# Performance work log

Hardware: AMD Instinct MI355X
Metric: run time of the kernel (lower is better)

## Reference

```python
import jax, jax.numpy as jnp
from jax import lax
import numpy as np

D_MODEL = 2048
BATCH = 4
SEQ = 4096
DEPTH = 1

HEAD_DIM = 128
Q_BLOCK = 128
A_Q_HEADS = 8
A_KV_HEADS = 2
A_REP = A_Q_HEADS // A_KV_HEADS
ROPE_THETA = 10000.0
ROPE_AXIS_DIM = HEAD_DIM // 2
GRID_W = 64
B_WINDOWS = (128, 512, 2048)
B_DILATIONS = (1, 4, 16)
B_GROUPS = 3
B_HEADS_PER_GROUP = 4
B_HEADS = B_GROUPS * B_HEADS_PER_GROUP
B_SIDE = B_WINDOWS[0] // (2 * B_DILATIONS[0])
A_Q_W = A_Q_HEADS * HEAD_DIM
A_KV_W = A_KV_HEADS * HEAD_DIM
B_W = B_HEADS * HEAD_DIM
IN_WIDTHS = (A_Q_W, A_KV_W, A_KV_W, B_W, B_W, B_W, D_MODEL, D_MODEL)
IN_TOTAL = A_Q_W + 2 * A_KV_W + 3 * B_W + 2 * D_MODEL
A_OUT_W = A_Q_W
B_OUT_W = B_HEADS_PER_GROUP * HEAD_DIM
FFN_HIDDEN = -(-8 * D_MODEL // (3 * 256)) * 256
ALPHA = (2.0 * DEPTH) ** 0.25
BETA = (8.0 * DEPTH) ** -0.25
RMS_EPS = 1e-6
LN_EPS = 1e-5


def _layer_norm(x, g, b):
    x32 = x.astype(jnp.float32)
    mu = jnp.mean(x32, axis=-1, keepdims=True)
    var = jnp.mean(jnp.square(x32 - mu), axis=-1, keepdims=True)
    y = (x32 - mu) * lax.rsqrt(var + LN_EPS) * g.astype(jnp.float32) + b.astype(jnp.float32)
    return y.astype(x.dtype)


def _rms_norm(x, g):
    x32 = x.astype(jnp.float32)
    y = x32 * lax.rsqrt(jnp.mean(jnp.square(x32), axis=-1, keepdims=True) + RMS_EPS)
    return (y * g.astype(jnp.float32)).astype(x.dtype)


def _axial_rope_tables(seq_len):
    rows = seq_len // GRID_W
    row_id = jnp.broadcast_to(jnp.arange(rows)[:, None], (rows, GRID_W)).reshape(-1)
    col_id = jnp.broadcast_to(jnp.arange(GRID_W)[None, :], (rows, GRID_W)).reshape(-1)
    n_freq = ROPE_AXIS_DIM // 2
    freqs = ROPE_THETA ** (-jnp.arange(n_freq, dtype=jnp.float32) / n_freq)
    ang_r = row_id.astype(jnp.float32)[:, None] * freqs[None, :]
    ang_c = col_id.astype(jnp.float32)[:, None] * freqs[None, :]
    return (jnp.cos(ang_r), jnp.sin(ang_r), jnp.cos(ang_c), jnp.sin(ang_c))


def _rotate_half(xh, cos, sin):
    x1, x2 = jnp.split(xh, 2, axis=-1)
    c = cos[None, :, None, :]
    s = sin[None, :, None, :]
    return jnp.concatenate([x1 * c - x2 * s, x2 * c + x1 * s], axis=-1)


def _apply_axial_rope(x, tabs):
    cos_r, sin_r, cos_c, sin_c = tabs
    xr = _rotate_half(x[..., :ROPE_AXIS_DIM], cos_r, sin_r)
    xc = _rotate_half(x[..., ROPE_AXIS_DIM:], cos_c, sin_c)
    return jnp.concatenate([xr, xc], axis=-1).astype(x.dtype)


def _gqa_blocks(q, k, v):
    bsz, seq_len = q.shape[0], q.shape[1]
    nb = seq_len // Q_BLOCK
    qb = q.reshape(bsz, nb, Q_BLOCK, A_KV_HEADS, A_REP, HEAD_DIM).swapaxes(0, 1)

    def one_block(qblk):
        s = jnp.einsum('bqgrd,bkgd->bgrqk', qblk, k, preferred_element_type=jnp.float32)
        p = jax.nn.softmax(s, axis=-1)
        return jnp.einsum('bgrqk,bkgd->bqgrd', p.astype(v.dtype), v)

    o = lax.map(one_block, qb)
    return o.swapaxes(0, 1).reshape(bsz, seq_len, A_OUT_W)


def _dilated_offsets():
    side = jnp.arange(-B_SIDE, B_SIDE + 1, dtype=jnp.int32)
    return jnp.stack([dil * side for dil in B_DILATIONS], axis=0)


def _alibi_slopes():
    i = jnp.arange(1, B_HEADS + 1, dtype=jnp.float32)
    return (2.0 ** (-8.0 * i / B_HEADS)).reshape(B_GROUPS, B_HEADS_PER_GROUP)


def _dilated_window_attention(q, k, v):
    bsz, seq_len = q.shape[0], q.shape[1]
    nb = seq_len // Q_BLOCK
    offs = _dilated_offsets()
    bias = -_alibi_slopes()[:, :, None] * jnp.abs(offs).astype(jnp.float32)[:, None, :]
    g_idx = jnp.arange(B_GROUPS)[None, :, None]

    def one_block(n):
        t = n * Q_BLOCK + jnp.arange(Q_BLOCK)
        pos = t[:, None, None] + offs[None, :, :]
        valid = (pos >= 0) & (pos < seq_len)
        pos_c = jnp.clip(pos, 0, seq_len - 1)
        qblk = lax.dynamic_slice_in_dim(q, n * Q_BLOCK, Q_BLOCK, axis=1)
        ks = k[:, pos_c, g_idx]
        vs = v[:, pos_c, g_idx]
        s = jnp.einsum('bqghd,bqgjhd->bqghj', qblk, ks, preferred_element_type=jnp.float32) + bias
        s = jnp.where(valid[None, :, :, None, :], s, -jnp.inf)
        lse = jax.nn.logsumexp(s, axis=-1, keepdims=True)
        p = jnp.exp(s - lse)
        o = jnp.einsum('bqghj,bqgjhd->bqghd', p.astype(v.dtype), vs)
        w = jax.nn.softmax(lse[..., 0], axis=2)
        return jnp.einsum('bqgh,bqghd->bqhd', w.astype(o.dtype), o)

    o = lax.map(one_block, jnp.arange(nb))
    return o.swapaxes(0, 1).reshape(bsz, seq_len, B_OUT_W)


def _hybrid_layer(x, w_in, b_gate, q_norm_a, k_norm_a, w_proj_a, w_proj_b, w_out,
                  ln1_g, ln1_b, w_ffn_gate, w_ffn_up, w_ffn_down, ln2_g, ln2_b, rope_tabs):
    bsz, seq_len, _ = x.shape
    scale = HEAD_DIM ** -0.5
    split_pts = [int(p) for p in np.cumsum(IN_WIDTHS)[:-1]]
    qa, ka, va, qb, kb, vb, ga, gb = jnp.split(x @ w_in, split_pts, axis=-1)
    qa = _apply_axial_rope(_rms_norm(qa.reshape(bsz, seq_len, A_Q_HEADS, HEAD_DIM), q_norm_a), rope_tabs)
    ka = _apply_axial_rope(_rms_norm(ka.reshape(bsz, seq_len, A_KV_HEADS, HEAD_DIM), k_norm_a), rope_tabs)
    va = va.reshape(bsz, seq_len, A_KV_HEADS, HEAD_DIM)
    out_a = _gqa_blocks(qa * scale, ka, va)
    shp = (bsz, seq_len, B_GROUPS, B_HEADS_PER_GROUP, HEAD_DIM)
    out_b = _dilated_window_attention(qb.reshape(shp) * scale, kb.reshape(shp), vb.reshape(shp))
    gate_a = jax.nn.sigmoid(ga + b_gate[0])
    gate_b = jax.nn.sigmoid(gb + b_gate[1])
    mixed = (gate_a * (out_a @ w_proj_a) + gate_b * (out_b @ w_proj_b)) @ w_out
    x = _layer_norm(ALPHA * x + mixed, ln1_g, ln1_b)
    h = jax.nn.silu(x @ w_ffn_gate) * (x @ w_ffn_up)
    x = _layer_norm(ALPHA * x + h @ w_ffn_down, ln2_g, ln2_b)
    return x


def setup_inputs(seed: int = 0) -> dict:
    key = jax.random.key(seed)
    ks = jax.random.split(key, 16)
    f32 = jnp.float32

    def nrm(k, shape, fan_in, s=1.0):
        return jax.random.normal(k, shape, f32) * (s * fan_in ** -0.5)

    col_scale = jnp.concatenate([jnp.full((w,), sc, f32) for w, sc in
                                 zip(IN_WIDTHS, (1.0, 1.0, BETA, 1.0, 1.0, BETA, 1.0, 1.0))])
    return {
        'x': jax.random.normal(ks[0], (BATCH, SEQ, D_MODEL), f32),
        'w_in': nrm(ks[1], (DEPTH, D_MODEL, IN_TOTAL), D_MODEL) * col_scale,
        'b_gate': 0.02 * jax.random.normal(ks[2], (DEPTH, 2, D_MODEL), f32),
        'q_norm_a': 1.0 + 0.02 * jax.random.normal(ks[3], (DEPTH, HEAD_DIM), f32),
        'k_norm_a': 1.0 + 0.02 * jax.random.normal(ks[4], (DEPTH, HEAD_DIM), f32),
        'w_proj_a': nrm(ks[5], (DEPTH, A_OUT_W, D_MODEL), A_OUT_W, BETA),
        'w_proj_b': nrm(ks[6], (DEPTH, B_OUT_W, D_MODEL), B_OUT_W, BETA),
        'w_out': nrm(ks[7], (DEPTH, D_MODEL, D_MODEL), D_MODEL, BETA),
        'ln1_g': 1.0 + 0.02 * jax.random.normal(ks[8], (DEPTH, D_MODEL), f32),
        'ln1_b': 0.02 * jax.random.normal(ks[9], (DEPTH, D_MODEL), f32),
        'w_ffn_gate': nrm(ks[10], (DEPTH, D_MODEL, FFN_HIDDEN), D_MODEL),
        'w_ffn_up': nrm(ks[11], (DEPTH, D_MODEL, FFN_HIDDEN), D_MODEL),
        'w_ffn_down': nrm(ks[12], (DEPTH, FFN_HIDDEN, D_MODEL), FFN_HIDDEN, BETA),
        'ln2_g': 1.0 + 0.02 * jax.random.normal(ks[13], (DEPTH, D_MODEL), f32),
        'ln2_b': 0.02 * jax.random.normal(ks[14], (DEPTH, D_MODEL), f32),
    }


def reference(x, w_in, b_gate, q_norm_a, k_norm_a, w_proj_a, w_proj_b, w_out,
              ln1_g, ln1_b, w_ffn_gate, w_ffn_up, w_ffn_down, ln2_g, ln2_b):
    rope_tabs = _axial_rope_tables(x.shape[1])
    for l in range(DEPTH):
        x = _hybrid_layer(x, w_in[l], b_gate[l], q_norm_a[l], k_norm_a[l], w_proj_a[l], w_proj_b[l],
                          w_out[l], ln1_g[l], ln1_b[l], w_ffn_gate[l], w_ffn_up[l], w_ffn_down[l],
                          ln2_g[l], ln2_b[l], rope_tabs)
    return x
```

## Files before the change

### kernel.hip

```cpp
#include <hip/hip_runtime.h>
#include <hip/hip_bf16.h>
#include <hip/hip_cooperative_groups.h>
#include <cstdio>
#include <cstdint>
#include <cmath>
namespace cg = cooperative_groups;
namespace pg8 {
#define PG8_LAS __attribute__((address_space(3)))
typedef unsigned short bf16_t;
typedef short bf16x8 __attribute__((ext_vector_type(8)));
typedef float f32x4 __attribute__((ext_vector_type(4)));
typedef unsigned u32x4 __attribute__((ext_vector_type(4)));
typedef int i32x4 __attribute__((ext_vector_type(4)));
typedef int i32x8 __attribute__((ext_vector_type(8)));
constexpr int BM = 256, BK = 64, HALF = 128, HTB = HALF * BK * 2  , STAGE_BYTES = 8 * HTB, NXCD = 8, WGM = 8;

__host__ __device__ __forceinline__ int lds_byte(int r, int c) { const int st = (r >> 4) * 2 + (c >> 5), rr = r & 15, cc = c & 31, ob = rr * 64 + cc * 2; return st * 1024 + (ob ^ (((ob >> 9) & 1) << 5)); }
__host__ __device__ __forceinline__ void stage_rc(int b, int& R, int& C) { const int st = b / 1024, sb = b % 1024, swz = sb ^ (((sb >> 9) & 1) << 5); R = (st >> 1) * 16 + swz / 64; C = (st & 1) * 32 + (swz % 64) / 2; }
__host__ __device__ __forceinline__ int perm32(int rho) { const int n = rho >> 4, i = rho & 15; return 8 * (i >> 2) + 4 * n + (i & 3); }

struct Unit { int pm, pn; };
struct Gemm { const bf16_t* A; const bf16_t* Bt; int M, N, K; };

struct StaticOrder {
    int nM, nN, nwg, G, c;
    __host__ __device__ void init(int M, int N, int G_, int c_) { nM = M / BM; nN = N / BM; nwg = nM * nN; G = G_; c = c_; }
    __host__ __device__ bool next(int i, Unit& u) const {
        const long L = (long)i * G + c; if (L >= nwg) return false;
        int wgid = (int)L; { const int q = nwg / NXCD, r = nwg % NXCD, xcd = wgid % NXCD, off = wgid / NXCD; wgid = (xcd < r ? xcd * (q + 1) : r * (q + 1) + (xcd - r) * q) + off; }
        const int nig = WGM * nN, gid = wgid / nig, fm = gid * WGM, gsz = (nM - fm) < WGM ? (nM - fm) : WGM;
        u.pm = fm + ((wgid % nig) % gsz); u.pn = (wgid % nig) / gsz; return true;
    }
    __device__ __forceinline__ void a_ready(const Unit&) const {}
    __device__ __forceinline__ void done(const Unit&) const {}
};

typedef float f32x2_t __attribute__((ext_vector_type(2))); typedef __bf16 bf16x2_t __attribute__((ext_vector_type(2)));
__device__ __forceinline__ unsigned cvt_pk_bf16(float lo, float hi) { f32x2_t v = {lo, hi}; bf16x2_t b = __builtin_convertvector(v, bf16x2_t); return __builtin_bit_cast(unsigned, b); }
typedef float f32x2 __attribute__((ext_vector_type(2)));
typedef unsigned u32x2 __attribute__((ext_vector_type(2)));
__device__ __forceinline__ float sigmoid_f(float x) { return __builtin_amdgcn_rcpf(1.0f + __builtin_amdgcn_exp2f(-1.4426950408889634f * x)); }
__device__ __forceinline__ float bf_lo(unsigned w) { return __uint_as_float(w << 16); }
__device__ __forceinline__ float bf_hi(unsigned w) { return __uint_as_float(w & 0xffff0000u); }

struct EpiQKVG {
    static constexpr bool PERM = true, AFTER_DRAIN = false;
    bf16_t* QKV; bf16_t* G; const float* bgate; float sc;
    __device__ __forceinline__ void operator()(const f32x4 (&acc)[2][2][4][2], const Unit& u, int wr, int wc, int fr, int fq) const {
        const int row0 = u.pm * BM + wr * 64 + fr;
        if (u.pn < 24) {
            const int col0 = u.pn * BM + wc * 32 + 8 * fq;
#pragma unroll
            for (int ai = 0; ai < 2; ++ai)
#pragma unroll
                for (int m = 0; m < 4; ++m) { bf16_t* rowp = QKV + (size_t)(row0 + ai * HALF + m * 16) * 6144 + col0;
#pragma unroll
                    for (int bj = 0; bj < 2; ++bj) { const f32x4 v0 = acc[ai][bj][m][0] * sc, v1 = acc[ai][bj][m][1] * sc;
                        u32x4 w; w.x = cvt_pk_bf16(v0[0], v0[1]); w.y = cvt_pk_bf16(v0[2], v0[3]); w.z = cvt_pk_bf16(v1[0], v1[1]); w.w = cvt_pk_bf16(v1[2], v1[3]);
                        *(u32x4*)(rowp + bj * HALF) = w; } }
        } else {
            const int col0 = (u.pn - 24) * BM + wc * 32 + 8 * fq;
            f32x4 bv[2][2];
#pragma unroll
            for (int bj = 0; bj < 2; ++bj)
#pragma unroll
                for (int n = 0; n < 2; ++n) bv[bj][n] = *(const f32x4*)(bgate + col0 + bj * HALF + 4 * n);
#pragma unroll
            for (int ai = 0; ai < 2; ++ai)
#pragma unroll
                for (int m = 0; m < 4; ++m) { bf16_t* rowp = G + (size_t)(row0 + ai * HALF + m * 16) * 4096 + col0;
#pragma unroll
                    for (int bj = 0; bj < 2; ++bj) { f32x4 v0 = acc[ai][bj][m][0] * sc + bv[bj][0], v1 = acc[ai][bj][m][1] * sc + bv[bj][1];
#pragma unroll
                        for (int e = 0; e < 4; ++e) { v0[e] = sigmoid_f(v0[e]); v1[e] = sigmoid_f(v1[e]); }
                        u32x4 w; w.x = cvt_pk_bf16(v0[0], v0[1]); w.y = cvt_pk_bf16(v0[2], v0[3]); w.z = cvt_pk_bf16(v1[0], v1[1]); w.w = cvt_pk_bf16(v1[2], v1[3]);
                        *(u32x4*)(rowp + bj * HALF) = w; } }
        }
    }
};

struct EpiGateA {
    static constexpr bool PERM = false, AFTER_DRAIN = false;
    float* T; const bf16_t* G;
    __device__ __forceinline__ void operator()(const f32x4 (&acc)[2][2][4][2], const Unit& u, int wr, int wc, int fr, int fq) const {
        const int row0 = u.pm * BM + wr * 64 + fr, col0 = u.pn * BM + wc * 32 + 4 * fq;
#pragma unroll
        for (int ai = 0; ai < 2; ++ai)
#pragma unroll
            for (int m = 0; m < 4; ++m) { const size_t r = (size_t)(row0 + ai * HALF + m * 16);
#pragma unroll
                for (int bj = 0; bj < 2; ++bj)
#pragma unroll
                    for (int n = 0; n < 2; ++n) { const int c = col0 + bj * HALF + n * 16;
                        const u32x2 g = *(const u32x2*)(G + r * 4096 + c); const f32x4 a = acc[ai][bj][m][n];
                        f32x4 o; o[0] = a[0] * bf_lo(g.x); o[1] = a[1] * bf_hi(g.x); o[2] = a[2] * bf_lo(g.y); o[3] = a[3] * bf_hi(g.y);
                        *(f32x4*)(T + r * 2048 + c) = o; }
                if (m & 1) asm volatile("" ::: "memory"); }
    }
};

struct EpiGateB {
    static constexpr bool PERM = true, AFTER_DRAIN = false;
    const float* T; const bf16_t* G; bf16_t* MP;
    __device__ __forceinline__ void operator()(const f32x4 (&acc)[2][2][4][2], const Unit& u, int wr, int wc, int fr, int fq) const {
        const int row0 = u.pm * BM + wr * 64 + fr, col0 = u.pn * BM + wc * 32 + 8 * fq;
#pragma unroll
        for (int ai = 0; ai < 2; ++ai)
#pragma unroll
            for (int m = 0; m < 4; ++m) { const size_t r = (size_t)(row0 + ai * HALF + m * 16);
#pragma unroll
                for (int bj = 0; bj < 2; ++bj) { const int c = col0 + bj * HALF;
                    const u32x4 g = *(const u32x4*)(G + r * 4096 + 2048 + c);
                    const f32x4 t0 = *(const f32x4*)(T + r * 2048 + c), t1 = *(const f32x4*)(T + r * 2048 + c + 4);
                    const f32x4 a0 = acc[ai][bj][m][0], a1 = acc[ai][bj][m][1];
                    u32x4 w;
                    w.x = cvt_pk_bf16(t0[0] + a0[0] * bf_lo(g.x), t0[1] + a0[1] * bf_hi(g.x));
                    w.y = cvt_pk_bf16(t0[2] + a0[2] * bf_lo(g.y), t0[3] + a0[3] * bf_hi(g.y));
                    w.z = cvt_pk_bf16(t1[0] + a1[0] * bf_lo(g.z), t1[1] + a1[1] * bf_hi(g.z));
                    w.w = cvt_pk_bf16(t1[2] + a1[2] * bf_lo(g.w), t1[3] + a1[3] * bf_hi(g.w));
                    *(u32x4*)(MP + r * 2048 + c) = w; }
                if (m & 1) asm volatile("" ::: "memory"); }
    }
};

struct EpiResid {
    static constexpr bool PERM = false, AFTER_DRAIN = false;
    const float* base; float* out; float alpha;
    __device__ __forceinline__ void operator()(const f32x4 (&acc)[2][2][4][2], const Unit& u, int wr, int wc, int fr, int fq) const {
        const int row0 = u.pm * BM + wr * 64 + fr, col0 = u.pn * BM + wc * 32 + 4 * fq;
#pragma unroll
        for (int ai = 0; ai < 2; ++ai)
#pragma unroll
            for (int m = 0; m < 4; ++m) { const size_t r = (size_t)(row0 + ai * HALF + m * 16);
#pragma unroll
                for (int bj = 0; bj < 2; ++bj)
#pragma unroll
                    for (int n = 0; n < 2; ++n) { const int c = col0 + bj * HALF + n * 16;
                        const f32x4 b = *(const f32x4*)(base + r * 2048 + c);
                        *(f32x4*)(out + r * 2048 + c) = b * alpha + acc[ai][bj][m][n]; }
                if (m & 1) asm volatile("" ::: "memory"); }
    }
};

struct EpiSwiGLU {
    static constexpr bool PERM = true, AFTER_DRAIN = false;
    bf16_t* H;
    __device__ __forceinline__ void operator()(const f32x4 (&acc)[2][2][4][2], const Unit& u, int wr, int wc, int fr, int fq) const {
        const int row0 = u.pm * BM + wr * 64 + fr, col0 = u.pn * HALF + wc * 32 + 8 * fq;
#pragma unroll
        for (int ai = 0; ai < 2; ++ai)
#pragma unroll
            for (int m = 0; m < 4; ++m) { bf16_t* rowp = H + (size_t)(row0 + ai * HALF + m * 16) * 5632 + col0;
                f32x4 h0, h1;
#pragma unroll
                for (int e = 0; e < 4; ++e) { const float g0 = acc[ai][0][m][0][e], g1 = acc[ai][0][m][1][e];
                    h0[e] = g0 * sigmoid_f(g0) * acc[ai][1][m][0][e]; h1[e] = g1 * sigmoid_f(g1) * acc[ai][1][m][1][e]; }
                u32x4 w; w.x = cvt_pk_bf16(h0[0], h0[1]); w.y = cvt_pk_bf16(h0[2], h0[3]); w.z = cvt_pk_bf16(h1[0], h1[1]); w.w = cvt_pk_bf16(h1[2], h1[3]);
                *(u32x4*)rowp = w; }
    }
};

template <class Epi, class Sched, bool ALIGN_EPI = false, bool SP2 = false, bool F8 = false>
// ... 187 lines not shown
    p1 = __builtin_amdgcn_mfma_f32_32x32x16_bf16(b1, qr[d0], p1, 0, 0, 0); }
}
__device__ __forceinline__ int v_st(int k, int c) { const int kk = (k & ~0xC) | ((k & 4) << 1) | ((k & 8) >> 1); return ((kk >> 3) * 4 + (c >> 5)) * 512 + ((kk & 7) * 32 + (c & 31)) * 2; }
__device__ __forceinline__ int v_rd_base(int lane) { return ((lane & 3) << 3) | (((lane >> 2) & 3) << 6) | (((lane >> 4) & 1) << 5) | (((lane >> 5) & 1) << 8); }
constexpr int v_rd_off(int d0, int ks, int half) { return d0 * 512 + ks * 4096 + half * 2048; }
template <int OFF> __device__ __forceinline__ s16x4 tr_read(int vb) {
  s16x4 r; asm volatile("ds_read_b64_tr_b16 %0, %1 offset:%2" : "=&v"(r) : "v"(vb), "i"(OFF) : "memory"); return r;
}
template <int D0> __device__ __forceinline__ void pv_one(f32x16& od, int vb, bf16x8 pa0, bf16x8 pa1, bf16x8 pa2, bf16x8 pa3) {
  const s16x4 l0 = tr_read<v_rd_off(D0, 0, 0)>(vb), h0 = tr_read<v_rd_off(D0, 0, 1)>(vb), l1 = tr_read<v_rd_off(D0, 1, 0)>(vb), h1 = tr_read<v_rd_off(D0, 1, 1)>(vb);
  const s16x4 l2 = tr_read<v_rd_off(D0, 2, 0)>(vb), h2 = tr_read<v_rd_off(D0, 2, 1)>(vb), l3 = tr_read<v_rd_off(D0, 3, 0)>(vb), h3 = tr_read<v_rd_off(D0, 3, 1)>(vb);
  asm volatile("s_waitcnt lgkmcnt(0)" ::: "memory"); SBAR();
#define PK(L, H) (bf16x8){L[0], L[1], L[2], L[3], H[0], H[1], H[2], H[3]}
  od = __builtin_amdgcn_mfma_f32_32x32x16_bf16(pa0, PK(l0, h0), od, 0, 0, 0);
  od = __builtin_amdgcn_mfma_f32_32x32x16_bf16(pa1, PK(l1, h1), od, 0, 0, 0);
  od = __builtin_amdgcn_mfma_f32_32x32x16_bf16(pa2, PK(l2, h2), od, 0, 0, 0);
  od = __builtin_amdgcn_mfma_f32_32x32x16_bf16(pa3, PK(l3, h3), od, 0, 0, 0);
#undef PK
}
__device__ __forceinline__ void pv_d0(f32x16* o, int vb, bf16x8 pa0, bf16x8 pa1, bf16x8 pa2, bf16x8 pa3) {
  pv_one<0>(o[0], vb, pa0, pa1, pa2, pa3); pv_one<1>(o[1], vb, pa0, pa1, pa2, pa3); pv_one<2>(o[2], vb, pa0, pa1, pa2, pa3); pv_one<3>(o[3], vb, pa0, pa1, pa2, pa3);
}

template <bool WIN>
__device__ __forceinline__ void attn_unit(const bf16* __restrict__ Qb, long ldq, const bf16* __restrict__ Kh, const bf16* __restrict__ Vh, long ldk,
                                          bf16* __restrict__ Ob, long ldo, int NT, char* lds, int e0, float slope2, float* __restrict__ lse_out, long ldl, const int tid) {
  const int wid = tid >> 6, lane = tid & 63, r32 = lane & 31, hi = lane >> 5;
  bf16* V_lds = (bf16*)lds; bf16* K_lds = (bf16*)(lds + 2 * SHM_V);
  float* ws = (float*)(lds + 2 * SHM_V + 2 * SHM_K) + wid * 64; float* li_l = ws; float* al_l = ws + 32;
  float m_reg = WIN ? -1e20f : -1e30f, l_reg = 0; f32x16 o[4] = {}; bf16x8 qr[8];
  const bf16* Qw = Qb + (long)(wid * QBLK + r32) * ldq + hi * 8;
#pragma unroll
  for (int d0 = 0; d0 < 8; ++d0) qr[d0] = *reinterpret_cast<const bf16x8*>(Qw + d0 * 16);
  const int sr = tid >> 4, sc = (tid & 15) * 8, vst0 = v_st(sr, sc), vst1 = v_st(32 + sr, sc);
  const int vb0 = (int)(uintptr_t)V_lds + v_rd_base(lane);
  float ef = (float)(e0 + 4 * hi - (wid * QBLK + r32));
  struct { bf16x8 vs0, vs1, ks0, ks1; } sr_[2];
  const unsigned voff0 = (unsigned)(sr * (int)ldk + sc) * 2u, voff1 = voff0 + (unsigned)(32 * (int)ldk) * 2u;
#define SLOAD(i, k0) do { const char* vt_ = (const char*)Vh + (size_t)(k0) * (size_t)ldk * 2; const char* kt_ = (const char*)Kh + (size_t)(k0) * (size_t)ldk * 2; \
    sr_[i].vs0 = *reinterpret_cast<const bf16x8*>(vt_ + voff0); sr_[i].vs1 = *reinterpret_cast<const bf16x8*>(vt_ + voff1); \
    sr_[i].ks0 = *reinterpret_cast<const bf16x8*>(kt_ + voff0); sr_[i].ks1 = *reinterpret_cast<const bf16x8*>(kt_ + voff1); } while (0)
#define SWRITE(b, i) do { *(bf16x8*)((char*)V_lds + (b) * SHM_V + vst0) = sr_[i].vs0;          \
    *(bf16x8*)((char*)V_lds + (b) * SHM_V + vst1) = sr_[i].vs1; int kc = sc * 2;               \
    *(bf16x8*)((char*)K_lds + (b) * SHM_K + KSWZ(sr, kc)) = sr_[i].ks0;                       \
    *(bf16x8*)((char*)K_lds + (b) * SHM_K + KSWZ(32 + sr, kc)) = sr_[i].ks1; } while (0)
#define SWAIT() do { asm volatile("s_waitcnt vmcnt(4)" ::: "memory"); } while (0)
#define RESC(a) do { if (__any((a) < 1.f)) { if (hi == 0) al_l[r32] = (a); asm volatile("s_waitcnt lgkmcnt(0)" ::: "memory"); \
    for (int d = 0; d < 4; ++d) for (int r = 0; r < 16; ++r) o[d][r] *= al_l[crow(r, hi)]; } } while (0)
#define PSM(P0, P1, MN, AL) do { if constexpr (WIN) { partialSM_win(P0, P1, m_reg, MN, AL, ef, slope2); ef += 64.f; } else partialSM(P0, P1, m_reg, MN, AL); } while (0)
// ... 8 lines not shown
    finishSM(pA0, pA1, alA, l_reg, pa0, pa1, pa2, pa3); SBAR();
    SLOAD(SO, (j + 2) * KVBLK); SBAR();
    pv_d0(o, vb0, pa0, pa1, pa2, pa3); PSM(pB0, pB1, mnB, alB);
    __syncthreads(); SWAIT(); SWRITE(0, SE);
    RESC(alB); __syncthreads();
    SBAR(); qkt(pA0, pA1, K_lds, qr, r32, hi);
    finishSM(pB0, pB1, alB, l_reg, pa0, pa1, pa2, pa3); SBAR();
    if (j + 3 < NT) SLOAD(SE, (j + 3) * KVBLK); SBAR();
    pv_d0(o, vb0 + (int)SHM_V, pa0, pa1, pa2, pa3); PSM(pA0, pA1, mnA, alA);
    __syncthreads(); SWAIT(); SWRITE(1, SO);
    RESC(alA); __syncthreads();
  }
  SBAR(); qkt(pB0, pB1, (bf16*)((char*)K_lds + SHM_K), qr, r32, hi);
  finishSM(pA0, pA1, alA, l_reg, pa0, pa1, pa2, pa3); SBAR();
  pv_d0(o, vb0, pa0, pa1, pa2, pa3); PSM(pB0, pB1, mnB, alB);
  __syncthreads(); RESC(alB);
  finishSM(pB0, pB1, alB, l_reg, pa0, pa1, pa2, pa3); SBAR();
  pv_d0(o, vb0 + (int)SHM_V, pa0, pa1, pa2, pa3);
  if (hi == 0) li_l[r32] = l_reg; asm volatile("s_waitcnt lgkmcnt(0)" ::: "memory");
  if constexpr (WIN) { if (hi == 0) lse_out[(long)(wid * QBLK + r32) * ldl] = (m_reg + __builtin_amdgcn_logf(l_reg)) * 0.6931471805599453f; }
  float rli[16];
#pragma unroll
  for (int r = 0; r < 16; ++r) rli[r] = __builtin_amdgcn_rcpf(li_l[crow(r, hi)]);
  bf16* Ow = Ob + (long)(wid * QBLK) * ldo;
#pragma unroll
  for (int r = 0; r < 16; ++r) { int orow = crow(r, hi);
    for (int d0 = 0; d0 < 4; ++d0) Ow[(long)orow * ldo + d0 * 32 + r32] = __float2bfloat16(o[d0][r] * rli[r]); }
#undef SLOAD
#undef SWRITE
#undef SWAIT
#undef RESC
#undef PSM
}
#undef KSWZ
#undef SBAR
}
#define LAS __attribute__((address_space(3)))
#define XB_TMO      128
#define XB_XCNT(j)  (256  + 64 * (j))
#define XB_XSUB(j)  (1280 + 64 * (j))
#define XB_XGEN(j)  (2304 + 64 * (j))
#define XB_TOP      3328
#define XB_TOPGEN   3392
#define XCD_BAR_WORDS 3456
#define XB_SPIN_CAP (1u << 18)

__device__ __forceinline__ unsigned xb_ld(unsigned* p)              { return __hip_atomic_load(p, __ATOMIC_RELAXED, __HIP_MEMORY_SCOPE_AGENT); }
__device__ __forceinline__ unsigned xb_add(unsigned* p, unsigned v) { return __hip_atomic_fetch_add(p, v, __ATOMIC_RELAXED, __HIP_MEMORY_SCOPE_AGENT); }
__device__ __forceinline__ unsigned xb_xcc_id() { return (unsigned)__builtin_amdgcn_s_getreg((3 << 11) | 20) & 0xFu; }
#define XB_SPIN(cond, bar) do { unsigned _sp = 0; while (cond) { __builtin_amdgcn_s_sleep(1); \
// ... 40 lines not shown
            const unsigned tg = og / nx;
            if (og + 1u == (tg + 1u) * nx) xb_add(&bar[XB_TOPGEN], 1u);
            else XB_SPIN(xb_ld(&bar[XB_TOPGEN]) == tg, bar);
            __builtin_amdgcn_fence(__ATOMIC_ACQUIRE, "agent");
            xb_add(&bar[XB_XGEN(b.x)], 1u);
            asm volatile("s_waitcnt vmcnt(0)" ::: "memory");
        } else {
            XB_SPIN(xb_ld(&bar[XB_XGEN(b.x)]) == gen, bar);
            __builtin_amdgcn_fence(__ATOMIC_ACQUIRE, "agent");
            asm volatile("s_waitcnt vmcnt(0)" ::: "memory");
        }
    }
    __syncthreads();
}

typedef unsigned short bf16u;
typedef unsigned v4u __attribute__((ext_vector_type(4)));
typedef unsigned v2u __attribute__((ext_vector_type(2)));
typedef float f32x4 __attribute__((ext_vector_type(4)));

constexpr int M = 16384, DM = 2048, SEQ = 4096, NIN = 10240, NQKV = 6144, NGATE = 4096, FF = 5632;
constexpr float ALPHA = 1.189207115002721f;
constexpr float RMS_EPS = 1e-6f, LN_EPS = 1e-5f;
constexpr float W8_SCALE = 64.f;
constexpr int NTHR = 512, NWAVES = 8;
constexpr int LDS_BYTES = 131072 + 2048;

constexpr size_t MiB = 1u << 20;
constexpr size_t WS_WGU = 1 * MiB, WS_WDN = 45 * MiB, WS_WOUT = 67 * MiB, WS_WPA = 75 * MiB, WS_WPB = 79 * MiB;
constexpr size_t WS_WIN = 81 * MiB, WS_XB = 121 * MiB, WS_QKV = 185 * MiB, WS_G = 377 * MiB, WS_END = 505 * MiB;
constexpr size_t WS_OA = 81 * MiB, WS_OBP = 113 * MiB, WS_LSE = 161 * MiB, WS_OB = 162 * MiB;
constexpr size_t WS_MP = 185 * MiB, WS_X1B = 249 * MiB, WS_H = 313 * MiB;

struct Params {
    const float *x, *w_in, *b_gate, *qn, *kn, *wpa, *wpb, *wout, *ln1g, *ln1b, *wg, *wu, *wd, *ln2g, *ln2b;
    float* out; unsigned char* ws;
};

__device__ __forceinline__ unsigned f2bf(float f) { unsigned u = __builtin_bit_cast(unsigned, f); return (u + 0x7fffu + ((u >> 16) & 1u)) >> 16; }
__device__ __forceinline__ unsigned pk2(float lo, float hi) { return f2bf(lo) | (f2bf(hi) << 16); }
__device__ __forceinline__ float bf2f(unsigned short h) { return __uint_as_float((unsigned)h << 16); }
__device__ __forceinline__ float wave_sum(float v) {
#pragma unroll
    for (int o = 1; o < 64; o <<= 1) v += __shfl_xor(v, o);
    return v;
}

__device__ __forceinline__ void transpose_item(const float* W, int K, int N, bf16u* WT, int k0, int n0, int drow0, LAS float* scr, int lane) {
#pragma unroll 8
    for (int i = 0; i < 32; ++i) { const int kk = 2 * i + (lane >> 5); scr[kk * 33 + (lane & 31)] = W[(size_t)(k0 + kk) * N + n0 + (lane & 31)]; }
    asm volatile("s_waitcnt lgkmcnt(0)" ::: "memory");
    const int c = lane & 7;
#pragma unroll
    for (int j = 0; j < 4; ++j) { const int n = (lane >> 3) + 8 * j; const LAS float* s = scr + (8 * c) * 33 + n;
        v4u o; o.x = pk2(s[0 * 33], s[1 * 33]); o.y = pk2(s[2 * 33], s[3 * 33]); o.z = pk2(s[4 * 33], s[5 * 33]); o.w = pk2(s[6 * 33], s[7 * 33]);
        *(v4u*)(WT + (size_t)(drow0 + n) * K + k0 + 8 * c) = o; }
    asm volatile("s_waitcnt lgkmcnt(0)" ::: "memory");
}

__device__ __forceinline__ unsigned pk4_fp8(float a, float b, float c, float d) {
    int w = __builtin_amdgcn_cvt_pk_fp8_f32(a, b, 0, false); w = __builtin_amdgcn_cvt_pk_fp8_f32(c, d, w, true); return (unsigned)w; }
__device__ __forceinline__ void transpose_item8(const float* W, int K, int N, unsigned char* WT, int k0, int n0, int drow0, LAS float* scr, int lane, float scale) {
#pragma unroll 8
    for (int i = 0; i < 32; ++i) { const int kk = 2 * i + (lane >> 5); scr[kk * 33 + (lane & 31)] = W[(size_t)(k0 + kk) * N + n0 + (lane & 31)]; }
    asm volatile("s_waitcnt lgkmcnt(0)" ::: "memory");
    const int c = lane & 3;
#pragma unroll
    for (int j = 0; j < 2; ++j) { const int n = (lane >> 2) + 16 * j; const LAS float* s = scr + (16 * c) * 33 + n;
        v4u o;
        o.x = pk4_fp8(s[0 * 33] * scale, s[1 * 33] * scale, s[2 * 33] * scale, s[3 * 33] * scale);
        o.y = pk4_fp8(s[4 * 33] * scale, s[5 * 33] * scale, s[6 * 33] * scale, s[7 * 33] * scale);
        o.z = pk4_fp8(s[8 * 33] * scale, s[9 * 33] * scale, s[10 * 33] * scale, s[11 * 33] * scale);
        o.w = pk4_fp8(s[12 * 33] * scale, s[13 * 33] * scale, s[14 * 33] * scale, s[15 * 33] * scale);
        *(v4u*)(WT + (size_t)(drow0 + n) * K + k0 + 16 * c) = o; }
    asm volatile("s_waitcnt lgkmcnt(0)" ::: "memory");
}

__device__ __forceinline__ void ln_row(const float* src, const float* g, const float* b, float* dst, bf16u* dstb, int lane) {
    const f32x4* xr = (const f32x4*)src + lane;
    f32x4 v[8]; float s = 0.f;
#pragma unroll
    for (int j = 0; j < 8; ++j) { v[j] = xr[64 * j]; s += (v[j].x + v[j].y) + (v[j].z + v[j].w); }
    const float mean = wave_sum(s) * (1.f / DM); float s2 = 0.f;
#pragma unroll
// ... 38 lines not shown
    unsigned char* ws = p.ws;
    bf16u* WGU = (bf16u*)(ws + WS_WGU); bf16u* WDN = (bf16u*)(ws + WS_WDN); bf16u* WOUT = (bf16u*)(ws + WS_WOUT);
    bf16u* WPA = (bf16u*)(ws + WS_WPA); bf16u* WPB = (bf16u*)(ws + WS_WPB); bf16u* WINT = (bf16u*)(ws + WS_WIN);
    bf16u* XB = (bf16u*)(ws + WS_XB); bf16u* QKV = (bf16u*)(ws + WS_QKV); bf16u* GB = (bf16u*)(ws + WS_G);
    bf16u* OA = (bf16u*)(ws + WS_OA); bf16u* OBP = (bf16u*)(ws + WS_OBP); float* LSE = (float*)(ws + WS_LSE); bf16u* OB = (bf16u*)(ws + WS_OB);
    bf16u* MP = (bf16u*)(ws + WS_MP); bf16u* X1B = (bf16u*)(ws + WS_X1B); bf16u* HB = (bf16u*)(ws + WS_H);
    LAS unsigned char* ldsl = (LAS unsigned char*)lds;
    unsigned* barw = (unsigned*)ws;
    volatile LAS unsigned* MISC = (volatile LAS unsigned*)(ldsl + 131072 + 1024);
    { FRESH_LANE(l0); if (wave == 0 && l0 < 2) MISC[l0] = 0u; if (bx == 0) for (int i = wave * 64 + l0; i < XCD_BAR_WORDS; i += NTHR) __hip_atomic_store(barw + i, 0u, __ATOMIC_RELAXED, __HIP_MEMORY_SCOPE_AGENT); }
#define SEAM() do { FRESH_LANE(ls_); xcd_barrier(xbar, wave == 0 && ls_ == 0); } while (0)

    for (int rep_ = 0; rep_ < REP_P0; ++rep_) {
        FRESH_LANE(lane); const int tid = wave * 64 + lane;
        LAS float* scr = (LAS float*)(ldsl + wave * 8704);
        constexpr int I_IN = 32 * 320, I_G = 32 * 176, I_U = I_G, I_D = 88 * 64, I_O = 32 * 64, I_PA = 16 * 64, I_PB = 8 * 64;
        constexpr int NITEMS = I_IN + I_G + I_U + I_D + I_O + I_PA + I_PB;
        for (int it = gw; it < NITEMS; it += NGW) {
            int r = it;
            if (r < I_IN) { const int kb = r / 320, nb = r % 320; transpose_item8(p.w_in, 2048, NIN, (unsigned char*)WINT, 64 * kb, 32 * nb, 32 * nb, scr, lane, W8_SCALE); continue; } r -= I_IN;
            if (r < I_G) { const int kb = r / 176, nb = r % 176, n0 = 32 * nb; transpose_item(p.wg, 2048, FF, WGU, 64 * kb, n0, 256 * (n0 >> 7) + (n0 & 127), scr, lane); continue; } r -= I_G;
            if (r < I_U) { const int kb = r / 176, nb = r % 176, n0 = 32 * nb; transpose_item(p.wu, 2048, FF, WGU, 64 * kb, n0, 256 * (n0 >> 7) + 128 + (n0 & 127), scr, lane); continue; } r -= I_U;
            if (r < I_D) { const int kb = r / 64, nb = r % 64; transpose_item(p.wd, FF, 2048, WDN, 64 * kb, 32 * nb, 32 * nb, scr, lane); continue; } r -= I_D;
            if (r < I_O) { const int kb = r / 64, nb = r % 64; transpose_item(p.wout, 2048, 2048, WOUT, 64 * kb, 32 * nb, 32 * nb, scr, lane); continue; } r -= I_O;
            if (r < I_PA) { const int kb = r / 64, nb = r % 64; transpose_item(p.wpa, 1024, 2048, WPA, 64 * kb, 32 * nb, 32 * nb, scr, lane); continue; } r -= I_PA;
            { const int kb = r / 64, nb = r % 64; transpose_item(p.wpb, 512, 2048, WPB, 64 * kb, 32 * nb, 32 * nb, scr, lane); }
        }
        const size_t n16 = (size_t)M * DM / 16;
        for (size_t i = (size_t)bx * NTHR + tid; i < n16; i += (size_t)G * NTHR) {
            const f32x4 a = ((const f32x4*)p.x)[4 * i], b = ((const f32x4*)p.x)[4 * i + 1], c = ((const f32x4*)p.x)[4 * i + 2], d = ((const f32x4*)p.x)[4 * i + 3];
            v4u o; o.x = pk4_fp8(a.x, a.y, a.z, a.w); o.y = pk4_fp8(b.x, b.y, b.z, b.w); o.z = pk4_fp8(c.x, c.y, c.z, c.w); o.w = pk4_fp8(d.x, d.y, d.z, d.w);
            ((v4u*)XB)[i] = o;
        }
    }
    grid.sync();
    XcdBarrier xbar; { FRESH_LANE(l1); xbar = xcd_barrier_post(barw, MISC, wave == 0 && l1 == 0); }

    for (int rep_ = 0; rep_ < REP_P1; ++rep_) {
        pg8::Gemm g{XB, WINT, M, NIN, DM}; pg8::StaticOrder S; S.init(M, NIN, G, bx);
        pg8::EpiQKVG E{QKV, GB, p.b_gate, 1.f / W8_SCALE};
        FRESH_LANE(lane); pg8::gemm_phase<pg8::EpiQKVG, pg8::StaticOrder, true, PG8_SP2, true>(ldsl, g, S, E, wave * 64 + lane);
    }
    SEAM();

    {
        FRESH_LANE(lane);
        const int i = lane & 31, h2 = lane >> 5;
        const float freq = __builtin_amdgcn_exp2f(-(float)i * (13.287712379549449f / 32.f));
        const float gq0 = p.qn[i], gq1 = p.qn[i + 32], gq2 = p.qn[i + 64], gq3 = p.qn[i + 96];
// ... 7 lines not shown
            for (int it = 0; it < 5; ++it) {
                const int head = 2 * it + h2; bf16u* hp = QKV + (size_t)t * NQKV + head * 128;
                float a = bf2f(hp[i]), b = bf2f(hp[i + 32]), c = bf2f(hp[i + 64]), d = bf2f(hp[i + 96]);
                float ss = (a * a + b * b) + (c * c + d * d);
#pragma unroll
                for (int o = 1; o < 32; o <<= 1) ss += __shfl_xor(ss, o);
                const float rs = 1.f / sqrtf(ss * (1.f / 128.f) + RMS_EPS);
                const bool isq = head < 8;
                a *= rs * (isq ? gq0 : gk0); b *= rs * (isq ? gq1 : gk1); c *= rs * (isq ? gq2 : gk2); d *= rs * (isq ? gq3 : gk3);
                hp[i] = (bf16u)f2bf(a * cr - b * sr); hp[i + 32] = (bf16u)f2bf(b * cr + a * sr);
                hp[i + 64] = (bf16u)f2bf(c * cc - d * sc); hp[i + 96] = (bf16u)f2bf(d * cc + c * sc);
            }
        }
    }
    SEAM();

    {
        FRESH_LANE(lane); const int tid = wave * 64 + lane;
        const att::bf16* Q = (const att::bf16*)QKV;
        for (int rep_ = 0; rep_ < REP_A; ++rep_)
        for (int u = vcu; u < 512; u += G) {
            const int bk = u >> 6, b = bk >> 1, kvh = bk & 1, rem = u & 63, hq = kvh * 4 + (rem >> 4), qblk = rem & 15;
            const size_t row0 = (size_t)b * SEQ;
            att::attn_unit<false>(Q + (row0 + qblk * 256) * NQKV + hq * 128, NQKV, Q + row0 * NQKV + 1024 + kvh * 128, Q + row0 * NQKV + 1280 + kvh * 128, NQKV,
                                  (att::bf16*)OA + (row0 + qblk * 256) * 1024 + hq * 128, 1024, SEQ / 64, (char*)lds, 0, 0.f, nullptr, 0, tid);
        }
        FRESH_LANE(laneb); const int tidb = wave * 64 + laneb;
        for (int rep_ = 0; rep_ < REP_B; ++rep_)
        for (int u = vcu; u < 768; u += G) {
            const int g = u >> 8, idx = u & 255, b = idx >> 6, h = (idx >> 4) & 3, sub = idx & 15;
            const int dil = g == 0 ? 1 : (g == 1 ? 4 : 16), lsub = SEQ / dil;
            const int c = g == 0 ? 0 : (g == 1 ? (sub >> 2) : sub), qblk = g == 0 ? sub : (g == 1 ? (sub & 3) : 0);
            const int q0 = qblk * 256, NT = g == 2 ? 4 : 6;
            int kv0 = q0 - 64; if (kv0 > lsub - 64 * NT) kv0 = lsub - 64 * NT; if (kv0 < 0) kv0 = 0;
            const int gh = g * 4 + h;
            const float slope2 = __builtin_amdgcn_exp2f(-8.f * (float)(gh + 1) / 12.f) * (float)dil * 1.4426950408889634f;
            const size_t row0 = (size_t)b * SEQ + c;
            att::attn_unit<true>(Q + (row0 + (size_t)dil * q0) * NQKV + 1536 + gh * 128, (long)dil * NQKV,
                                 Q + (row0 + (size_t)dil * kv0) * NQKV + 3072 + gh * 128, Q + (row0 + (size_t)dil * kv0) * NQKV + 4608 + gh * 128, (long)dil * NQKV,
                                 (att::bf16*)OBP + (size_t)g * M * 512 + (row0 + (size_t)dil * q0) * 512 + h * 128, (long)dil * 512, NT, (char*)lds, kv0 - q0, slope2,
                                 LSE + (size_t)g * M * 4 + (row0 + (size_t)dil * q0) * 4 + h, (long)dil * 4, tidb);
        }
    }
    SEAM();

    {
        FRESH_LANE(lane);
        for (int t = gw; t < M; t += NGW) {
            const int h = lane >> 4;
            const float l0 = LSE[(size_t)t * 4 + h], l1 = LSE[(size_t)M * 4 + (size_t)t * 4 + h], l2 = LSE[(size_t)2 * M * 4 + (size_t)t * 4 + h];
            const float mx = fmaxf(l0, fmaxf(l1, l2));
            float w0 = __expf(l0 - mx), w1 = __expf(l1 - mx), w2 = __expf(l2 - mx); const float inv = 1.f / (w0 + w1 + w2); w0 *= inv; w1 *= inv; w2 *= inv;
            const v4u a = ((const v4u*)(OBP + (size_t)t * 512))[lane], b = ((const v4u*)(OBP + (size_t)M * 512 + (size_t)t * 512))[lane], c = ((const v4u*)(OBP + (size_t)2 * M * 512 + (size_t)t * 512))[lane];
            v4u o;
#pragma unroll
            for (int e = 0; e < 4; ++e) {
                const float lo = w0 * __uint_as_float(a[e] << 16) + w1 * __uint_as_float(b[e] << 16) + w2 * __uint_as_float(c[e] << 16);
                const float hi = w0 * __uint_as_float(a[e] & 0xffff0000u) + w1 * __uint_as_float(b[e] & 0xffff0000u) + w2 * __uint_as_float(c[e] & 0xffff0000u);
                o[e] = pk2(lo, hi); }
            ((v4u*)(OB + (size_t)t * 512))[lane] = o;
        }
        pg8::Gemm g{OA, WPA, M, DM, 1024}; pg8::StaticOrder S; S.init(M, DM, G, bx);
        pg8::EpiGateA E{p.out, GB};
        FRESH_LANE(lane2); pg8::gemm_phase<pg8::EpiGateA, pg8::StaticOrder, true, PG8_SP2>(ldsl, g, S, E, wave * 64 + lane2);
    }
    SEAM();

    {
        pg8::Gemm g{OB, WPB, M, DM, 512}; pg8::StaticOrder S; S.init(M, DM, G, bx);
        pg8::EpiGateB E{p.out, GB, MP};
        FRESH_LANE(lane2); pg8::gemm_phase<pg8::EpiGateB, pg8::StaticOrder, true, PG8_SP2>(ldsl, g, S, E, wave * 64 + lane2);
    }
    SEAM();

    {
        pg8::Gemm g{MP, WOUT, M, DM, DM}; pg8::StaticOrder S; S.init(M, DM, G, bx);
        pg8::EpiResid E{p.x, p.out, ALPHA};
        FRESH_LANE(lane2); pg8::gemm_phase<pg8::EpiResid, pg8::StaticOrder, true, PG8_SP2>(ldsl, g, S, E, wave * 64 + lane2);
    }
    SEAM();

    for (int rep_ = 0; rep_ < REP_SYNC; ++rep_) SEAM();
    for (int rep_ = 1; rep_ < REP_LN; ++rep_) { FRESH_LANE(lane); for (int t = gw; t < M; t += NGW) ln_row(p.out + (size_t)t * DM, p.ln1g, p.ln1b, (float*)(ws + WS_H) + (size_t)t * DM, X1B + (size_t)t * DM, lane); }
    { FRESH_LANE(lane); for (int t = gw; t < M; t += NGW) ln_row(p.out + (size_t)t * DM, p.ln1g, p.ln1b, p.out + (size_t)t * DM, X1B + (size_t)t * DM, lane); }
    SEAM();

    for (int rep_ = 0; rep_ < REP_P7; ++rep_) {
        pg8::Gemm g{X1B, WGU, M, 2 * FF, DM}; pg8::StaticOrder S; S.init(M, 2 * FF, G, bx);
        pg8::EpiSwiGLU E{HB};
        FRESH_LANE(lane2); pg8::gemm_phase<pg8::EpiSwiGLU, pg8::StaticOrder, true, PG8_SP2>(ldsl, g, S, E, wave * 64 + lane2);
    }
    SEAM();

    {
        pg8::Gemm g{HB, WDN, M, DM, FF}; pg8::StaticOrder S; S.init(M, DM, G, bx);
        pg8::EpiResid E{p.out, p.out, ALPHA};
        FRESH_LANE(lane2); pg8::gemm_phase<pg8::EpiResid, pg8::StaticOrder, true, PG8_SP2>(ldsl, g, S, E, wave * 64 + lane2);
    }
    SEAM();

    { FRESH_LANE(lane); for (int t = gw; t < M; t += NGW) ln_row(p.out + (size_t)t * DM, p.ln2g, p.ln2b, p.out + (size_t)t * DM, nullptr, lane); }
}

extern "C" void kernel_launch(void* const* d_in, const int* in_sizes, int n_in, void* d_out, int out_size, void* d_ws, size_t ws_size, hipStream_t stream) {
    static int grid = 0;
    if (grid == 0) {
        if (n_in != 15 || in_sizes[0] != M * DM || out_size != M * DM || ws_size < WS_END) {
            fprintf(stderr, "kernel_launch: shape mismatch n_in %d in0 %d out %d ws %zu (need %zu)\n", n_in, n_in > 0 ? in_sizes[0] : -1, out_size, ws_size, (size_t)WS_END); grid = -1; return; }
        int dev = 0, cus = 0, per_cu = 0;
        hipGetDevice(&dev); hipDeviceGetAttribute(&cus, hipDeviceAttributeMultiprocessorCount, dev);
        if (hipFuncSetAttribute((const void*)mega_fwd, hipFuncAttributeMaxDynamicSharedMemorySize, LDS_BYTES) != hipSuccess) { fprintf(stderr, "kernel_launch: hipFuncSetAttribute failed\n"); grid = -1; return; }
        if (hipOccupancyMaxActiveBlocksPerMultiprocessor(&per_cu, (const void*)mega_fwd, NTHR, LDS_BYTES) != hipSuccess || per_cu < 1) { fprintf(stderr, "kernel_launch: occupancy query gave %d\n", per_cu); per_cu = 1; }
        (void)hipGetLastError();
        grid = cus * per_cu;
    }
    if (grid < 0) return;
    Params p{};
    p.x = (const float*)d_in[0]; p.w_in = (const float*)d_in[1]; p.b_gate = (const float*)d_in[2]; p.qn = (const float*)d_in[3]; p.kn = (const float*)d_in[4];
    p.wpa = (const float*)d_in[5]; p.wpb = (const float*)d_in[6]; p.wout = (const float*)d_in[7]; p.ln1g = (const float*)d_in[8]; p.ln1b = (const float*)d_in[9];
// ... 7 lines not shown
```

Baseline: 2.161 ms.

## Run the attention projection and output GEMMs in FP8 with scaled epilogues

Converts the projection-A, projection-B and output GEMMs to FP8. Their weights are transposed into FP8 with a fixed scale. The attention output, the mixed branch-B output and the gated MP buffer are written as FP8 with per-tensor static scales, and the GEMM epilogues take matching descale factors. This halves activation and weight traffic for these three GEMMs and uses the faster FP8 matrix path, at the risk of accuracy loss and overflow from the fixed scales.

```diff
diff --git a/kernel.hip b/kernel.hip
--- a/kernel.hip
+++ b/kernel.hip
@@ -42,6 +42,8 @@
 __device__ __forceinline__ float sigmoid_f(float x) { return __builtin_amdgcn_rcpf(1.0f + __builtin_amdgcn_exp2f(-1.4426950408889634f * x)); }
 __device__ __forceinline__ float bf_lo(unsigned w) { return __uint_as_float(w << 16); }
 __device__ __forceinline__ float bf_hi(unsigned w) { return __uint_as_float(w & 0xffff0000u); }
+__device__ __forceinline__ unsigned pk4_fp8(float a, float b, float c, float d) {
+    int w = __builtin_amdgcn_cvt_pk_fp8_f32(a, b, 0, false); w = __builtin_amdgcn_cvt_pk_fp8_f32(c, d, w, true); return (unsigned)w; }
 
 struct EpiQKVG {
     static constexpr bool PERM = true, AFTER_DRAIN = false;
@@ -81,7 +83,7 @@
 
 struct EpiGateA {
     static constexpr bool PERM = false, AFTER_DRAIN = false;
-    float* T; const bf16_t* G;
+    float* T; const bf16_t* G; float sc;
     __device__ __forceinline__ void operator()(const f32x4 (&acc)[2][2][4][2], const Unit& u, int wr, int wc, int fr, int fq) const {
         const int row0 = u.pm * BM + wr * 64 + fr, col0 = u.pn * BM + wc * 32 + 4 * fq;
 #pragma unroll
@@ -94,14 +96,14 @@
                     for (int n = 0; n < 2; ++n) { const int c = col0 + bj * HALF + n * 16;
                         const u32x2 g = *(const u32x2*)(G + r * 4096 + c); const f32x4 a = acc[ai][bj][m][n];
                         f32x4 o; o[0] = a[0] * bf_lo(g.x); o[1] = a[1] * bf_hi(g.x); o[2] = a[2] * bf_lo(g.y); o[3] = a[3] * bf_hi(g.y);
-                        *(f32x4*)(T + r * 2048 + c) = o; }
+                        *(f32x4*)(T + r * 2048 + c) = o * sc; }
                 if (m & 1) asm volatile("" ::: "memory"); }
     }
 };
 
 struct EpiGateB {
     static constexpr bool PERM = true, AFTER_DRAIN = false;
-    const float* T; const bf16_t* G; bf16_t* MP;
+    const float* T; const bf16_t* G; unsigned char* MP; float sc, so;
     __device__ __forceinline__ void operator()(const f32x4 (&acc)[2][2][4][2], const Unit& u, int wr, int wc, int fr, int fq) const {
         const int row0 = u.pm * BM + wr * 64 + fr, col0 = u.pn * BM + wc * 32 + 8 * fq;
 #pragma unroll
@@ -113,19 +115,18 @@
                     const u32x4 g = *(const u32x4*)(G + r * 4096 + 2048 + c);
                     const f32x4 t0 = *(const f32x4*)(T + r * 2048 + c), t1 = *(const f32x4*)(T + r * 2048 + c + 4);
                     const f32x4 a0 = acc[ai][bj][m][0], a1 = acc[ai][bj][m][1];
-                    u32x4 w;
-                    w.x = cvt_pk_bf16(t0[0] + a0[0] * bf_lo(g.x), t0[1] + a0[1] * bf_hi(g.x));
-                    w.y = cvt_pk_bf16(t0[2] + a0[2] * bf_lo(g.y), t0[3] + a0[3] * bf_hi(g.y));
-                    w.z = cvt_pk_bf16(t1[0] + a1[0] * bf_lo(g.z), t1[1] + a1[1] * bf_hi(g.z));
-                    w.w = cvt_pk_bf16(t1[2] + a1[2] * bf_lo(g.w), t1[3] + a1[3] * bf_hi(g.w));
-                    *(u32x4*)(MP + r * 2048 + c) = w; }
+                    const f32x4 a0s = a0 * sc, a1s = a1 * sc;
+                    u32x2 w;
+                    w.x = pk4_fp8((t0[0] + a0s[0] * bf_lo(g.x)) * so, (t0[1] + a0s[1] * bf_hi(g.x)) * so, (t0[2] + a0s[2] * bf_lo(g.y)) * so, (t0[3] + a0s[3] * bf_hi(g.y)) * so);
+                    w.y = pk4_fp8((t1[0] + a1s[0] * bf_lo(g.z)) * so, (t1[1] + a1s[1] * bf_hi(g.z)) * so, (t1[2] + a1s[2] * bf_lo(g.w)) * so, (t1[3] + a1s[3] * bf_hi(g.w)) * so);
+                    *(u32x2*)(MP + r * 2048 + c) = w; }
                 if (m & 1) asm volatile("" ::: "memory"); }
     }
 };
 
 struct EpiResid {
     static constexpr bool PERM = false, AFTER_DRAIN = false;
-    const float* base; float* out; float alpha;
+    const float* base; float* out; float alpha, sc;
     __device__ __forceinline__ void operator()(const f32x4 (&acc)[2][2][4][2], const Unit& u, int wr, int wc, int fr, int fq) const {
         const int row0 = u.pm * BM + wr * 64 + fr, col0 = u.pn * BM + wc * 32 + 4 * fq;
 #pragma unroll
@@ -137,7 +138,7 @@
 #pragma unroll
                     for (int n = 0; n < 2; ++n) { const int c = col0 + bj * HALF + n * 16;
                         const f32x4 b = *(const f32x4*)(base + r * 2048 + c);
-                        *(f32x4*)(out + r * 2048 + c) = b * alpha + acc[ai][bj][m][n]; }
+                        *(f32x4*)(out + r * 2048 + c) = b * alpha + acc[ai][bj][m][n] * sc; }
                 if (m & 1) asm volatile("" ::: "memory"); }
     }
 };
@@ -371,9 +372,9 @@
   pv_one<0>(o[0], vb, pa0, pa1, pa2, pa3); pv_one<1>(o[1], vb, pa0, pa1, pa2, pa3); pv_one<2>(o[2], vb, pa0, pa1, pa2, pa3); pv_one<3>(o[3], vb, pa0, pa1, pa2, pa3);
 }
 
-template <bool WIN>
+template <bool WIN, bool OUT8 = false>
 __device__ __forceinline__ void attn_unit(const bf16* __restrict__ Qb, long ldq, const bf16* __restrict__ Kh, const bf16* __restrict__ Vh, long ldk,
-                                          bf16* __restrict__ Ob, long ldo, int NT, char* lds, int e0, float slope2, float* __restrict__ lse_out, long ldl, const int tid) {
+                                          bf16* __restrict__ Ob, long ldo, int NT, char* lds, int e0, float slope2, float* __restrict__ lse_out, long ldl, const int tid, const float oscale = 1.f) {
   const int wid = tid >> 6, lane = tid & 63, r32 = lane & 31, hi = lane >> 5;
   bf16* V_lds = (bf16*)lds; bf16* K_lds = (bf16*)(lds + 2 * SHM_V);
   float* ws = (float*)(lds + 2 * SHM_V + 2 * SHM_K) + wid * 64; float* li_l = ws; float* al_l = ws + 32;
@@ -428,10 +429,17 @@
   float rli[16];
 #pragma unroll
   for (int r = 0; r < 16; ++r) rli[r] = __builtin_amdgcn_rcpf(li_l[crow(r, hi)]);
+  if constexpr (OUT8) {
+    unsigned char* Ow = (unsigned char*)Ob + (long)(wid * QBLK) * ldo;
+#pragma unroll
+    for (int r = 0; r < 16; ++r) { int orow = crow(r, hi); const float s_ = rli[r] * oscale;
+      for (int d0 = 0; d0 < 4; ++d0) { const float v_ = o[d0][r] * s_; Ow[(long)orow * ldo + d0 * 32 + r32] = (unsigned char)__builtin_amdgcn_cvt_pk_fp8_f32(v_, v_, 0, false); } }
+  } else {
   bf16* Ow = Ob + (long)(wid * QBLK) * ldo;
 #pragma unroll
   for (int r = 0; r < 16; ++r) { int orow = crow(r, hi);
     for (int d0 = 0; d0 < 4; ++d0) Ow[(long)orow * ldo + d0 * 32 + r32] = __float2bfloat16(o[d0][r] * rli[r]); }
+  }
 #undef SLOAD
 #undef SWRITE
 #undef SWAIT
@@ -518,6 +526,7 @@
 constexpr int M = 16384, DM = 2048, SEQ = 4096, NIN = 10240, NQKV = 6144, NGATE = 4096, FF = 5632;
 constexpr float ALPHA = 1.189207115002721f;
 constexpr float RMS_EPS = 1e-6f, LN_EPS = 1e-5f;
+constexpr float OA8_SCALE = 256.f, OB8_SCALE = 8.f, MP8_SCALE = 32.f;
 constexpr float W8_SCALE = 64.f;
 constexpr int NTHR = 512, NWAVES = 8;
 constexpr int LDS_BYTES = 131072 + 2048;
@@ -554,8 +563,7 @@
     asm volatile("s_waitcnt lgkmcnt(0)" ::: "memory");
 }
 
-__device__ __forceinline__ unsigned pk4_fp8(float a, float b, float c, float d) {
-    int w = __builtin_amdgcn_cvt_pk_fp8_f32(a, b, 0, false); w = __builtin_amdgcn_cvt_pk_fp8_f32(c, d, w, true); return (unsigned)w; }
+using pg8::pk4_fp8;
 __device__ __forceinline__ void transpose_item8(const float* W, int K, int N, unsigned char* WT, int k0, int n0, int drow0, LAS float* scr, int lane, float scale) {
 #pragma unroll 8
     for (int i = 0; i < 32; ++i) { const int kk = 2 * i + (lane >> 5); scr[kk * 33 + (lane & 31)] = W[(size_t)(k0 + kk) * N + n0 + (lane & 31)]; }
@@ -640,9 +648,9 @@
             if (r < I_G) { const int kb = r / 176, nb = r % 176, n0 = 32 * nb; transpose_item(p.wg, 2048, FF, WGU, 64 * kb, n0, 256 * (n0 >> 7) + (n0 & 127), scr, lane); continue; } r -= I_G;
             if (r < I_U) { const int kb = r / 176, nb = r % 176, n0 = 32 * nb; transpose_item(p.wu, 2048, FF, WGU, 64 * kb, n0, 256 * (n0 >> 7) + 128 + (n0 & 127), scr, lane); continue; } r -= I_U;
             if (r < I_D) { const int kb = r / 64, nb = r % 64; transpose_item(p.wd, FF, 2048, WDN, 64 * kb, 32 * nb, 32 * nb, scr, lane); continue; } r -= I_D;
-            if (r < I_O) { const int kb = r / 64, nb = r % 64; transpose_item(p.wout, 2048, 2048, WOUT, 64 * kb, 32 * nb, 32 * nb, scr, lane); continue; } r -= I_O;
-            if (r < I_PA) { const int kb = r / 64, nb = r % 64; transpose_item(p.wpa, 1024, 2048, WPA, 64 * kb, 32 * nb, 32 * nb, scr, lane); continue; } r -= I_PA;
-            { const int kb = r / 64, nb = r % 64; transpose_item(p.wpb, 512, 2048, WPB, 64 * kb, 32 * nb, 32 * nb, scr, lane); }
+            if (r < I_O) { const int kb = r / 64, nb = r % 64; transpose_item8(p.wout, 2048, 2048, (unsigned char*)WOUT, 64 * kb, 32 * nb, 32 * nb, scr, lane, W8_SCALE); continue; } r -= I_O;
+            if (r < I_PA) { const int kb = r / 64, nb = r % 64; transpose_item8(p.wpa, 1024, 2048, (unsigned char*)WPA, 64 * kb, 32 * nb, 32 * nb, scr, lane, W8_SCALE); continue; } r -= I_PA;
+            { const int kb = r / 64, nb = r % 64; transpose_item8(p.wpb, 512, 2048, (unsigned char*)WPB, 64 * kb, 32 * nb, 32 * nb, scr, lane, W8_SCALE); }
         }
         const size_t n16 = (size_t)M * DM / 16;
         for (size_t i = (size_t)bx * NTHR + tid; i < n16; i += (size_t)G * NTHR) {
@@ -696,8 +704,8 @@
         for (int u = vcu; u < 512; u += G) {
             const int bk = u >> 6, b = bk >> 1, kvh = bk & 1, rem = u & 63, hq = kvh * 4 + (rem >> 4), qblk = rem & 15;
             const size_t row0 = (size_t)b * SEQ;
-            att::attn_unit<false>(Q + (row0 + qblk * 256) * NQKV + hq * 128, NQKV, Q + row0 * NQKV + 1024 + kvh * 128, Q + row0 * NQKV + 1280 + kvh * 128, NQKV,
-                                  (att::bf16*)OA + (row0 + qblk * 256) * 1024 + hq * 128, 1024, SEQ / 64, (char*)lds, 0, 0.f, nullptr, 0, tid);
+            att::attn_unit<false, true>(Q + (row0 + qblk * 256) * NQKV + hq * 128, NQKV, Q + row0 * NQKV + 1024 + kvh * 128, Q + row0 * NQKV + 1280 + kvh * 128, NQKV,
+                                  (att::bf16*)((unsigned char*)OA + (row0 + qblk * 256) * 1024 + hq * 128), 1024, SEQ / 64, (char*)lds, 0, 0.f, nullptr, 0, tid, OA8_SCALE);
         }
         FRESH_LANE(laneb); const int tidb = wave * 64 + laneb;
         for (int rep_ = 0; rep_ < REP_B; ++rep_)
@@ -726,31 +734,31 @@
             const float mx = fmaxf(l0, fmaxf(l1, l2));
             float w0 = __expf(l0 - mx), w1 = __expf(l1 - mx), w2 = __expf(l2 - mx); const float inv = 1.f / (w0 + w1 + w2); w0 *= inv; w1 *= inv; w2 *= inv;
             const v4u a = ((const v4u*)(OBP + (size_t)t * 512))[lane], b = ((const v4u*)(OBP + (size_t)M * 512 + (size_t)t * 512))[lane], c = ((const v4u*)(OBP + (size_t)2 * M * 512 + (size_t)t * 512))[lane];
-            v4u o;
+            float vv[8];
 #pragma unroll
             for (int e = 0; e < 4; ++e) {
-                const float lo = w0 * __uint_as_float(a[e] << 16) + w1 * __uint_as_float(b[e] << 16) + w2 * __uint_as_float(c[e] << 16);
-                const float hi = w0 * __uint_as_float(a[e] & 0xffff0000u) + w1 * __uint_as_float(b[e] & 0xffff0000u) + w2 * __uint_as_float(c[e] & 0xffff0000u);
-                o[e] = pk2(lo, hi); }
-            ((v4u*)(OB + (size_t)t * 512))[lane] = o;
+                vv[2 * e] = (w0 * __uint_as_float(a[e] << 16) + w1 * __uint_as_float(b[e] << 16) + w2 * __uint_as_float(c[e] << 16)) * OB8_SCALE;
+                vv[2 * e + 1] = (w0 * __uint_as_float(a[e] & 0xffff0000u) + w1 * __uint_as_float(b[e] & 0xffff0000u) + w2 * __uint_as_float(c[e] & 0xffff0000u)) * OB8_SCALE; }
+            v2u o; o.x = pk4_fp8(vv[0], vv[1], vv[2], vv[3]); o.y = pk4_fp8(vv[4], vv[5], vv[6], vv[7]);
+            ((v2u*)((unsigned char*)OB + (size_t)t * 512))[lane] = o;
         }
         pg8::Gemm g{OA, WPA, M, DM, 1024}; pg8::StaticOrder S; S.init(M, DM, G, bx);
-        pg8::EpiGateA E{p.out, GB};
-        FRESH_LANE(lane2); pg8::gemm_phase<pg8::EpiGateA, pg8::StaticOrder, true, PG8_SP2>(ldsl, g, S, E, wave * 64 + lane2);
+        pg8::EpiGateA E{p.out, GB, 1.f / (OA8_SCALE * W8_SCALE)};
+        FRESH_LANE(lane2); pg8::gemm_phase<pg8::EpiGateA, pg8::StaticOrder, true, PG8_SP2, true>(ldsl, g, S, E, wave * 64 + lane2);
     }
     SEAM();
 
     {
         pg8::Gemm g{OB, WPB, M, DM, 512}; pg8::StaticOrder S; S.init(M, DM, G, bx);
-        pg8::EpiGateB E{p.out, GB, MP};
-        FRESH_LANE(lane2); pg8::gemm_phase<pg8::EpiGateB, pg8::StaticOrder, true, PG8_SP2>(ldsl, g, S, E, wave * 64 + lane2);
+        pg8::EpiGateB E{p.out, GB, (unsigned char*)MP, 1.f / (OB8_SCALE * W8_SCALE), MP8_SCALE};
+        FRESH_LANE(lane2); pg8::gemm_phase<pg8::EpiGateB, pg8::StaticOrder, true, PG8_SP2, true>(ldsl, g, S, E, wave * 64 + lane2);
     }
     SEAM();
 
     {
         pg8::Gemm g{MP, WOUT, M, DM, DM}; pg8::StaticOrder S; S.init(M, DM, G, bx);
-        pg8::EpiResid E{p.x, p.out, ALPHA};
-        FRESH_LANE(lane2); pg8::gemm_phase<pg8::EpiResid, pg8::StaticOrder, true, PG8_SP2>(ldsl, g, S, E, wave * 64 + lane2);
+        pg8::EpiResid E{p.x, p.out, ALPHA, 1.f / (MP8_SCALE * W8_SCALE)};
+        FRESH_LANE(lane2); pg8::gemm_phase<pg8::EpiResid, pg8::StaticOrder, true, PG8_SP2, true>(ldsl, g, S, E, wave * 64 + lane2);
     }
     SEAM();
 
@@ -768,7 +776,7 @@
 
     {
         pg8::Gemm g{HB, WDN, M, DM, FF}; pg8::StaticOrder S; S.init(M, DM, G, bx);
-        pg8::EpiResid E{p.out, p.out, ALPHA};
+        pg8::EpiResid E{p.out, p.out, ALPHA, 1.f};
         FRESH_LANE(lane2); pg8::gemm_phase<pg8::EpiResid, pg8::StaticOrder, true, PG8_SP2>(ldsl, g, S, E, wave * 64 + lane2);
     }
     SEAM();
```

Measured after the change: 2.080 ms. 1.04x faster.
